# Kernel optimization log

Hardware: AMD Instinct MI355X
Metric: run time of the kernel (lower is better)

The kernel has to match this reference:

```python
import math
import jax
import jax.numpy as jnp
from jax import lax

D_MODEL = 1024
BATCH = 1
SEQ = 16384
DEPTH = 2

GRID_W = 64
CTX_LEN = 256
EPS = 1e-6
POOL_GROUPS = 4
POOL_WINDOWS = (2, 4, 8, 16)
POOL_WIDTH = D_MODEL // 4
POOL_GROUP_DIM = POOL_WIDTH // POOL_GROUPS
HEAD_DIM = 128
N_Q_HEADS = (D_MODEL - POOL_WIDTH) // HEAD_DIM
N_KV_HEADS = 2
ATT_WIDTH = N_Q_HEADS * HEAD_DIM
KV_WIDTH = N_KV_HEADS * HEAD_DIM
Q_BLOCK = 128
ROPE_THETA = 10000.0
ROPE_FREQS = HEAD_DIM // 4
EVEN_SPLITS = (POOL_WIDTH, 2 * POOL_WIDTH, 2 * POOL_WIDTH + ATT_WIDTH,
               2 * POOL_WIDTH + ATT_WIDTH + KV_WIDTH, 2 * POOL_WIDTH + ATT_WIDTH + 2 * KV_WIDTH)
EVEN_IN = 2 * POOL_WIDTH + 2 * ATT_WIDTH + 2 * KV_WIDTH
EVEN_MIX = POOL_WIDTH + ATT_WIDTH
HY_ORDER = 2
HY_WIDTH = 3 * D_MODEL // 4
HY_EMB = 33
HY_BANDS = (HY_EMB - 1) // 2
HY_HIDDEN = 64
HY_DECAY_TARGET = 1e-2
HY_FAST_DECAY = 0.3
HY_SLOW_DECAY = 1.5
FN_WIDTH = D_MODEL - HY_WIDTH
ODD_SPLITS = ((HY_ORDER + 1) * HY_WIDTH, (HY_ORDER + 2) * HY_WIDTH,
              (HY_ORDER + 2) * HY_WIDTH + FN_WIDTH)
ODD_IN = (HY_ORDER + 2) * HY_WIDTH + 2 * FN_WIDTH
ODD_MIX = HY_WIDTH + FN_WIDTH
N_EVEN = (DEPTH + 1) // 2
N_ODD = DEPTH // 2


def rmsnorm(x, g):
    xf = x.astype(jnp.float32)
    y = xf * lax.rsqrt(jnp.mean(xf * xf, axis=-1, keepdims=True) + EPS)
    return y.astype(x.dtype) * g


def modulation(cond, w_mod, b_mod):
    m = jax.nn.silu(cond) @ w_mod + b_mod
    return jnp.split(m, 3, axis=-1)


def to_heads(t, n_heads):
    return t.reshape(t.shape[:2] + (n_heads, HEAD_DIM))


def axial_rope_tables(row_idx, col_idx):
    inv_freq = ROPE_THETA ** (-jnp.arange(ROPE_FREQS, dtype=jnp.float32) / ROPE_FREQS)
    ang = jnp.stack([row_idx[:, None] * inv_freq, col_idx[:, None] * inv_freq], axis=1)
    ang = ang[:, None, :, None, :]
    return jnp.cos(ang), jnp.sin(ang)


def apply_rope(x, cos, sin):
    xr = x.reshape(x.shape[:-1] + (2, 2, ROPE_FREQS)).astype(jnp.float32)
    rot = jnp.concatenate([-xr[..., 1:, :], xr[..., :1, :]], axis=-2)
    return (xr * cos + rot * sin).astype(x.dtype).reshape(x.shape)


def blocked_attention(q, k, v):
    b, lq, hq, dh = q.shape
    hkv = k.shape[2]
    grp = hq // hkv
    nb = lq // Q_BLOCK
    qb = q.reshape(b, nb, Q_BLOCK, hkv, grp, dh).transpose(1, 0, 2, 3, 4, 5)
    scale = dh ** -0.5

    def one_block(qblk):
        s = jnp.einsum('bqhgd,bkhd->bhgqk', qblk, k, preferred_element_type=jnp.float32) * scale
        p = jax.nn.softmax(s, axis=-1).astype(v.dtype)
        return jnp.einsum('bhgqk,bkhd->bqhgd', p, v)

    o = lax.map(one_block, qb)
    return o.transpose(1, 0, 2, 3, 4, 5).reshape(b, lq, hq * dh)


def pool_mixer(u, w_grp, scale):
    b, L, _ = u.shape
    ug = u.reshape(b, L, POOL_GROUPS, POOL_GROUP_DIM).astype(jnp.float32)
    cs = jnp.concatenate([jnp.zeros((b, 1, POOL_GROUPS, POOL_GROUP_DIM), jnp.float32),
                          jnp.cumsum(ug, axis=1)], axis=1)
    t = jnp.arange(L)
    outs = []
    for gi, w in enumerate(POOL_WINDOWS):
        lo = jnp.clip(t - w // 2, 0, L)
        hi = jnp.clip(t + w // 2, 0, L)
        csg = cs[:, :, gi]
        win_sum = jnp.take(csg, hi, axis=1) - jnp.take(csg, lo, axis=1)
        cnt = (hi - lo).astype(jnp.float32)[None, :, None]
        outs.append(win_sum / cnt - ug[:, :, gi])
    d = jnp.stack(outs, axis=2).astype(u.dtype)
    y = jnp.einsum('blgc,gcd->blgd', d, w_grp)
    return y.reshape(b, L, POOL_WIDTH) * scale


def even_mix(a_val, a_gate, q, b_gate, k_all, v_all, pool_w, pool_scale, w_out):
    ya = pool_mixer(a_val, pool_w, pool_scale)
    yb = blocked_attention(q, k_all, v_all)
    y = jnp.concatenate([ya * jax.nn.silu(a_gate), yb * jax.nn.silu(b_gate)], axis=-1)
    return y @ w_out


def short_conv3(u, w, b):
    up = jnp.pad(u, ((0, 0), (1, 1), (0, 0)))
    return up[:, :-2] * w[0] + up[:, 1:-1] * w[1] + up[:, 2:] * w[2] + b


def hyena_filters(L, w1, b1, w2, b2, w3, freq):
    f32 = jnp.float32
    t = jnp.linspace(0.0, 1.0, L, dtype=f32)[:, None]
    w = 2.0 * math.pi * jnp.arange(L, dtype=f32)[:, None] / L
    f = jnp.linspace(1e-4, HY_BANDS - 1, HY_BANDS, dtype=f32)[None, :]
    emb = jnp.concatenate([t, jnp.cos(f * w), -jnp.sin(f * w)], axis=-1)
    fr = freq.astype(f32)
    hdn = jnp.sin(fr * (emb @ w1.astype(f32) + b1.astype(f32)))
    hdn = jnp.sin(fr * (hdn @ w2.astype(f32) + b2.astype(f32)))
    h = (hdn @ w3.astype(f32)).reshape(L, HY_ORDER, 2, HY_WIDTH)
    max_decay = math.log(HY_DECAY_TARGET) / HY_FAST_DECAY
    min_decay = math.log(HY_DECAY_TARGET) / HY_SLOW_DECAY
    deltas = jnp.linspace(min_decay, max_decay, HY_WIDTH, dtype=f32)
    decay = jnp.exp(-t * jnp.abs(deltas))
    h = h * decay[:, None, None, :]
    h = h / (jnp.sum(jnp.abs(h), axis=(0, 2), keepdims=True) + EPS)
    zero = jnp.zeros((1, HY_ORDER, HY_WIDTH), f32)
    return jnp.concatenate([h[:, :, 0], zero, h[:0:-1, :, 1]], axis=0)


def fft_long_conv(z, kfull):
    L = z.shape[1]
    zf = jnp.fft.rfft(z, n=2 * L, axis=1)
    kf = jnp.fft.rfft(kfull, n=2 * L, axis=0)
    return jnp.fft.irfft(zf * kf[None], n=2 * L, axis=1)[:, :L]


def hyena_mixer(u, conv_w, conv_b, w1, b1, w2, b2, w3, freq, skip):
    L = u.shape[1]
    uc = short_conv3(u, conv_w, conv_b)
    v, x1, x2 = jnp.split(uc, HY_ORDER + 1, axis=-1)
    k = hyena_filters(L, w1, b1, w2, b2, w3, freq)
    z = v.astype(jnp.float32)
    for o, gate_o in enumerate((x1, x2)):
        z = gate_o.astype(jnp.float32) * (fft_long_conv(z, k[:, o]) + skip[o].astype(jnp.float32) * z)
    return z.astype(u.dtype)


def fourier_mixer(u, w):
    y = jnp.fft.fft2(u.astype(jnp.float32), axes=(1, 2), norm='ortho').real
    return y.astype(u.dtype) @ w


def odd_mix(h, w_in, w_out, fn_w, conv_w, conv_b, w1, b1, w2, b2, w3, freq, skip):
    hy_in, hy_gate, fn_in, fn_gate = jnp.split(h @ w_in, ODD_SPLITS, axis=-1)
    yc = hyena_mixer(hy_in, conv_w, conv_b, w1, b1, w2, b2, w3, freq, skip)
    yd = fourier_mixer(fn_in, fn_w)
    y = jnp.concatenate([yc * jax.nn.silu(hy_gate), yd * jax.nn.silu(fn_gate)], axis=-1)
    return y @ w_out


def setup_inputs(seed: int = 0) -> dict:
    key = jax.random.key(seed)
    ks = jax.random.split(key, 26)

    def nrm(k, shape, s):
        return jax.random.normal(k, shape, jnp.float32) * s

    return {
        'x': nrm(ks[0], (BATCH, SEQ, D_MODEL), 1.0),
        'c': nrm(ks[1], (BATCH, D_MODEL), 1.0),
        'ctx': nrm(ks[2], (BATCH, CTX_LEN, D_MODEL), 1.0),
        'c_ctx': nrm(ks[3], (D_MODEL,), 1.0),
        'w_mod': nrm(ks[4], (DEPTH, D_MODEL, 3 * D_MODEL), 0.5 * D_MODEL ** -0.5),
        'b_mod': nrm(ks[5], (DEPTH, 3 * D_MODEL), 0.01),
        'norm_g': 1.0 + nrm(ks[6], (DEPTH, D_MODEL), 0.05),
        'ev_w_in': nrm(ks[7], (N_EVEN, D_MODEL, EVEN_IN), D_MODEL ** -0.5),
        'ev_w_out': nrm(ks[8], (N_EVEN, EVEN_MIX, D_MODEL), EVEN_MIX ** -0.5),
        'pool_w': nrm(ks[9], (N_EVEN, POOL_GROUPS, POOL_GROUP_DIM, POOL_GROUP_DIM), POOL_GROUP_DIM ** -0.5),
        'pool_scale': 1.0 + nrm(ks[10], (N_EVEN, POOL_WIDTH), 0.1),
        'q_norm_g': 1.0 + nrm(ks[11], (N_EVEN, HEAD_DIM), 0.05),
        'k_norm_g': 1.0 + nrm(ks[12], (N_EVEN, HEAD_DIM), 0.05),
        'od_w_in': nrm(ks[13], (N_ODD, D_MODEL, ODD_IN), D_MODEL ** -0.5),
        'od_w_out': nrm(ks[14], (N_ODD, ODD_MIX, D_MODEL), ODD_MIX ** -0.5),
        'hy_conv_w': nrm(ks[15], (N_ODD, 3, (HY_ORDER + 1) * HY_WIDTH), 3 ** -0.5),
        'hy_conv_b': nrm(ks[16], (N_ODD, (HY_ORDER + 1) * HY_WIDTH), 0.01),
        'hy_w1': nrm(ks[17], (N_ODD, HY_EMB, HY_HIDDEN), HY_EMB ** -0.5),
        'hy_b1': nrm(ks[18], (N_ODD, HY_HIDDEN), 0.1),
        'hy_w2': nrm(ks[19], (N_ODD, HY_HIDDEN, HY_HIDDEN), HY_HIDDEN ** -0.5),
        'hy_b2': nrm(ks[20], (N_ODD, HY_HIDDEN), 0.1),
        'hy_w3': nrm(ks[21], (N_ODD, HY_HIDDEN, HY_ORDER * 2 * HY_WIDTH), HY_HIDDEN ** -0.5),
        'hy_freq': 1.0 + nrm(ks[22], (N_ODD, HY_HIDDEN), 0.1),
        'hy_skip': nrm(ks[23], (N_ODD, HY_ORDER, HY_WIDTH), 1.0),
        'fn_w': nrm(ks[24], (N_ODD, FN_WIDTH, FN_WIDTH), FN_WIDTH ** -0.5),
        'final_g': 1.0 + nrm(ks[25], (D_MODEL,), 0.05),
    }


def reference(x, c, ctx, c_ctx, w_mod, b_mod, norm_g, ev_w_in, ev_w_out, pool_w, pool_scale,
              q_norm_g, k_norm_g, od_w_in, od_w_out, hy_conv_w, hy_conv_b, hy_w1, hy_b1, hy_w2, hy_b2,
              hy_w3, hy_freq, hy_skip, fn_w, final_g):
    n_tok = x.shape[1]
    rows = n_tok // GRID_W
    row_idx = jnp.broadcast_to(jnp.arange(rows, dtype=jnp.float32)[:, None], (rows, GRID_W)).reshape(-1)
    col_idx = jnp.broadcast_to(jnp.arange(GRID_W, dtype=jnp.float32)[None, :], (rows, GRID_W)).reshape(-1)
    cos, sin = axial_rope_tables(row_idx, col_idx)

    for i in range(DEPTH):
        li = i // 2
        is_even = i % 2 == 0
        ctx_needed = any(j % 2 == 0 for j in range(i + 1, DEPTH))
        shift, scale, gate = modulation(c[:, None, :], w_mod[i], b_mod[i])
        h = rmsnorm(x, norm_g[i]) * (1 + scale) + shift
        if is_even or ctx_needed:
            cshift, cscale, cgate = modulation(c_ctx[None, None, :], w_mod[i], b_mod[i])
            hc = rmsnorm(ctx, norm_g[i]) * (1 + cscale) + cshift
        if is_even:
            w_in = ev_w_in[li]
            a_val, a_gate, q, k, v, b_gate = jnp.split(h @ w_in, EVEN_SPLITS, axis=-1)
            q = apply_rope(rmsnorm(to_heads(q, N_Q_HEADS), q_norm_g[li]), cos, sin)
            k = apply_rope(rmsnorm(to_heads(k, N_KV_HEADS), k_norm_g[li]), cos, sin)
            if ctx_needed:
                ca_val, ca_gate, cq, ck, cv, cb_gate = jnp.split(hc @ w_in, EVEN_SPLITS, axis=-1)
            else:
                ck, cv = jnp.split(hc @ w_in[:, EVEN_SPLITS[2]:EVEN_SPLITS[4]], 2, axis=-1)
            ck = rmsnorm(to_heads(ck, N_KV_HEADS), k_norm_g[li])
            cv = to_heads(cv, N_KV_HEADS)
            k_all = jnp.concatenate([ck, k], axis=1)
            v_all = jnp.concatenate([cv, to_heads(v, N_KV_HEADS)], axis=1)
            y = even_mix(a_val, a_gate, q, b_gate, k_all, v_all, pool_w[li], pool_scale[li], ev_w_out[li])
            if ctx_needed:
                cq = rmsnorm(to_heads(cq, N_Q_HEADS), q_norm_g[li])
                yc = even_mix(ca_val, ca_gate, cq, cb_gate, ck, cv, pool_w[li], pool_scale[li], ev_w_out[li])
                ctx = ctx + cgate * yc
# ... rest of the reference not shown
```

## Files before the change

kernel.hip:

```cpp
#include <hip/hip_runtime.h>
#include <hip/hip_bf16.h>
#include <hip/hip_cooperative_groups.h>
#include <cstdio>
#include <cstdint>
namespace cg = cooperative_groups;

#ifndef MK_FUSE_NORM
#define MK_FUSE_NORM 0
#endif
#ifndef MK_MULTI
#define MK_MULTI 0
#endif

constexpr int L = 16384, DM = 1024, CTX = 256, LK = L + CTX;
constexpr int NPH = 12;
constexpr float EPS = 1e-6f;
constexpr size_t MiB = (size_t)1 << 20, KiB = 1024;
constexpr size_t WS_MOD = 0, WS_ROPE = 64 * KiB, WS_TW2 = 128 * KiB, WS_T = 256 * KiB, WS_PART = 768 * KiB;
constexpr size_t WS_WIN0 = 2 * MiB, WS_WOUT0 = 7 * MiB, WS_WIN1 = 9 * MiB, WS_WOUT1 = 17 * MiB, WS_W3T = 19 * MiB, WS_HD2B = 21 * MiB;
constexpr size_t WS_H = 30 * MiB, WS_AV = 63 * MiB, WS_AG = 79 * MiB, WS_Q = 87 * MiB, WS_K = 111 * MiB, WS_V = 120 * MiB, WS_BG = 129 * MiB;
constexpr size_t WS_BAR = 1600 * KiB; constexpr size_t WS_CNT = 1536 * KiB, WS_PARTIAL = 160 * MiB; constexpr size_t PARTIAL_FLOATS = 256 * 128 + 512;
constexpr size_t WS_H2 = MK_FUSE_NORM ? 63 * MiB : 30 * MiB;
constexpr size_t WS_P1T = 136 * MiB, WS_HT = 30 * MiB, WS_END = 256 * MiB;
constexpr int LDS_BYTES = 155648;
// ... 823 lines not shown
__device__ __forceinline__ float conv3_at(const bf16_t* __restrict__ row, int t, float w0, float w1, float w2, float b) {
  const unsigned tm = (unsigned)max(t - 1, 0), tp = (unsigned)min(t + 1, L - 1); float um = bf2f(row[tm]), up = bf2f(row[tp]); const float u0 = bf2f(row[(unsigned)t]);
  um = t > 0 ? um : 0.f; up = t < L - 1 ? up : 0.f;
  return w0 * um + w1 * u0 + w2 * up + b;
}


namespace mf {
typedef short bf16x8 __attribute__((ext_vector_type(8)));
typedef short bf16x4 __attribute__((ext_vector_type(4)));
constexpr int RS = 272, PL = 128 * RS;
constexpr int O_DRE = 0, O_DIM = PL, O_FRE = 2 * PL, O_FIM = 3 * PL, O_TWA = 4 * PL, O_TWB = 4 * PL + 1024, O_RED = 4 * PL + 2048;
__device__ __forceinline__ bf16x4 tr_rd(unsigned addr) { bf16x4 r; asm volatile("ds_read_b64_tr_b16 %0, %1" : "=&v"(r) : "v"(addr) : "memory"); return r; }
__device__ __forceinline__ bf16x8 negv(bf16x8 v) { u32x4 t = __builtin_bit_cast(u32x4, v); t.x ^= 0x80008000u; t.y ^= 0x80008000u; t.z ^= 0x80008000u; t.w ^= 0x80008000u; return __builtin_bit_cast(bf16x8, t); }
__device__ __forceinline__ bf16x8 cat(bf16x4 a, bf16x4 b) { return (bf16x8){a[0], a[1], a[2], a[3], b[0], b[1], b[2], b[3]}; }
__device__ __forceinline__ float2 twid(const char* lds, int idx, bool inv) {
  const float2 ta = ((const float2*)(lds + O_TWA))[idx >> 7], tb = ((const float2*)(lds + O_TWB))[idx & 127];
  float2 w = make_float2(ta.x * tb.x - ta.y * tb.y, ta.x * tb.y + ta.y * tb.x); if (inv) w.y = -w.y; return w;
}
template <bool INV, bool TW, int OUT>
__device__ __forceinline__ void dft_cols(char* lds, const float2* __restrict__ TW2, int tid) {
  const int lane = tid & 63, w = tid >> 6, g = lane >> 4, n16 = lane & 15, q = n16 >> 2, p = lane & 3;
  const unsigned base = (unsigned)(uintptr_t)lds;
  bf16x8 bre[4], bim[4];
  { bf16x4 t0[4], t1[4], u0[4], u1[4];
#pragma unroll
    for (int ks = 0; ks < 4; ++ks) { const unsigned a0 = base + RS * (32 * ks + 8 * g + q) + 16 * (2 * w + (p >> 1)) + 8 * (p & 1), a1 = a0 + 4 * RS;
      t0[ks] = tr_rd(a0 + O_DRE); t1[ks] = tr_rd(a1 + O_DRE); u0[ks] = tr_rd(a0 + O_DIM); u1[ks] = tr_rd(a1 + O_DIM); }
    asm volatile("s_waitcnt lgkmcnt(0)" ::: "memory"); __builtin_amdgcn_sched_barrier(0);
#pragma unroll
    for (int ks = 0; ks < 4; ++ks) { bre[ks] = cat(t0[ks], t1[ks]); bim[ks] = cat(u0[ks], u1[ks]); } }
  if (OUT != 0) __syncthreads();
  bf16x8 x2[4], x3[4];
#pragma unroll
  for (int ks = 0; ks < 4; ++ks) { x2[ks] = INV ? bim[ks] : negv(bim[ks]); x3[ks] = INV ? negv(bre[ks]) : bre[ks]; }
#pragma unroll 2
  for (int rb = 0; rb < 8; ++rb) {
    f32x4 dre = {0.f, 0.f, 0.f, 0.f}, dim = {0.f, 0.f, 0.f, 0.f};
    const char* fr = lds + O_FRE + RS * (n16 + 16 * rb) + 16 * g; const char* fi = fr + PL;
#pragma unroll
    for (int ks = 0; ks < 4; ++ks) { const bf16x8 afr = *(const bf16x8*)(fr + 64 * ks), afi = *(const bf16x8*)(fi + 64 * ks);
      dre = __builtin_amdgcn_mfma_f32_16x16x32_bf16(bre[ks], afr, dre, 0, 0, 0); dre = __builtin_amdgcn_mfma_f32_16x16x32_bf16(x2[ks], afi, dre, 0, 0, 0);
      if (OUT != 1) { dim = __builtin_amdgcn_mfma_f32_16x16x32_bf16(bim[ks], afr, dim, 0, 0, 0); dim = __builtin_amdgcn_mfma_f32_16x16x32_bf16(x3[ks], afi, dim, 0, 0, 0); } }
    const int row = 16 * rb + n16, c0 = 16 * w + 4 * g;
    float vr[4], vi[4];
#pragma unroll
    for (int r = 0; r < 4; ++r) { vr[r] = dre[r]; vi[r] = dim[r];
      if (TW) { const float2 t = twid(lds, row * (c0 + r), INV); const float a = vr[r] * t.x - vi[r] * t.y, b = vr[r] * t.y + vi[r] * t.x; vr[r] = a; vi[r] = b; } }
    if (OUT == 0) { u32x2 wr_, wi_; wr_.x = pk2(vr[0], vr[1]); wr_.y = pk2(vr[2], vr[3]); wi_.x = pk2(vi[0], vi[1]); wi_.y = pk2(vi[2], vi[3]);
      *(u32x2*)(lds + O_DRE + RS * row + 2 * c0) = wr_; *(u32x2*)(lds + O_DIM + RS * row + 2 * c0) = wi_; }
    else if (OUT == 1) { *(f32x4*)((float*)lds + 128 * row + c0) = (f32x4){vr[0], vr[1], vr[2], vr[3]}; }
    else { const f32x4 ta = *(const f32x4*)(TW2 + 128 * row + c0), tb = *(const f32x4*)(TW2 + 128 * row + c0 + 2);
      *(f32x4*)((float*)lds + 128 * row + c0) = (f32x4){vr[0] * ta.x + vi[0] * ta.y, vr[1] * ta.z + vi[1] * ta.w, vr[2] * tb.x + vi[2] * tb.y, vr[3] * tb.z + vi[3] * tb.w}; }
  }
  __syncthreads();
}
template <bool INV, bool TW>
__device__ __forceinline__ void dft_rows(char* lds, int tid) {
  const int lane = tid & 63, w = tid >> 6, g = lane >> 4, n16 = lane & 15;
  bf16x8 are[4], aim[4], x2[4], x3[4];
  { const char* pr = lds + O_DRE + RS * (n16 + 16 * w) + 16 * g; const char* pi = pr + PL;
#pragma unroll
    for (int ks = 0; ks < 4; ++ks) { are[ks] = *(const bf16x8*)(pr + 64 * ks); aim[ks] = *(const bf16x8*)(pi + 64 * ks); x2[ks] = INV ? aim[ks] : negv(aim[ks]); x3[ks] = INV ? negv(are[ks]) : are[ks]; } }
#pragma unroll 2
  for (int cbk = 0; cbk < 8; ++cbk) {
    f32x4 dre = {0.f, 0.f, 0.f, 0.f}, dim = {0.f, 0.f, 0.f, 0.f};
    const char* fr = lds + O_FRE + RS * (n16 + 16 * cbk) + 16 * g; const char* fi = fr + PL;
#pragma unroll
    for (int ks = 0; ks < 4; ++ks) { const bf16x8 bfr = *(const bf16x8*)(fr + 64 * ks), bfi = *(const bf16x8*)(fi + 64 * ks);
      dre = __builtin_amdgcn_mfma_f32_16x16x32_bf16(bfr, are[ks], dre, 0, 0, 0); dre = __builtin_amdgcn_mfma_f32_16x16x32_bf16(bfi, x2[ks], dre, 0, 0, 0);
      dim = __builtin_amdgcn_mfma_f32_16x16x32_bf16(bfi, x3[ks], dim, 0, 0, 0); dim = __builtin_amdgcn_mfma_f32_16x16x32_bf16(bfr, aim[ks], dim, 0, 0, 0); }
    const int row = 16 * w + n16, c0 = 16 * cbk + 4 * g;
    float vr[4], vi[4];
#pragma unroll
    for (int r = 0; r < 4; ++r) { vr[r] = dre[r]; vi[r] = dim[r];
      if (TW) { const float2 t = twid(lds, row * (c0 + r), INV); const float a = vr[r] * t.x - vi[r] * t.y, b = vr[r] * t.y + vi[r] * t.x; vr[r] = a; vi[r] = b; } }
    u32x2 wr_, wi_; wr_.x = pk2(vr[0], vr[1]); wr_.y = pk2(vr[2], vr[3]); wi_.x = pk2(vi[0], vi[1]); wi_.y = pk2(vi[2], vi[3]);
    *(u32x2*)(lds + O_DRE + RS * row + 2 * c0) = wr_; *(u32x2*)(lds + O_DIM + RS * row + 2 * c0) = wi_;
  }
  __syncthreads();
}
template <bool ODD>
__device__ __forceinline__ void pointwise(char* lds, int tid) {
#pragma unroll 1
  for (int j = 0; j < (ODD ? 16 : 17); ++j) {
    const int pq = j * 512 + tid;
    int k1, k2, q1, q2; bool act = true;
    if (ODD) { k1 = pq >> 7; k2 = pq & 127; q1 = 127 - k1; q2 = 127 - k2; }
    else if (pq < 8064) { k1 = 1 + (pq >> 7); k2 = pq & 127; q1 = 128 - k1; q2 = 127 - k2; }
    else if (pq < 8192) { k1 = 0; k2 = pq - 8064; q1 = 0; q2 = (128 - k2) & 127; act = k2 <= q2; }
    else if (pq < 8320) { k1 = 64; k2 = pq - 8192; q1 = 64; q2 = 127 - k2; act = k2 <= q2; }
    else { k1 = k2 = q1 = q2 = 0; act = false; }
    if (act) {
      bf16_t* r0 = (bf16_t*)(lds + O_DRE + RS * k1 + 2 * k2); bf16_t* i0 = (bf16_t*)(lds + O_DIM + RS * k1 + 2 * k2);
      bf16_t* r1 = (bf16_t*)(lds + O_DRE + RS * q1 + 2 * q2); bf16_t* i1 = (bf16_t*)(lds + O_DIM + RS * q1 + 2 * q2);
      const float cx = bf2f(*r0), cy = bf2f(*i0), dx = bf2f(*r1), dy = bf2f(*i1);
      const float zx = 0.5f * (cx + dx), zy = 0.5f * (cy - dy), kx = 0.5f * (cy + dy), ky = -0.5f * (cx - dx);
      const float yx = zx * kx - zy * ky, yy = zx * ky + zy * kx;
      *r0 = (bf16_t)f2bf(yx); *i0 = (bf16_t)f2bf(yy); *r1 = (bf16_t)f2bf(yx); *i1 = (bf16_t)f2bf(-yy);
    }
  }
  __syncthreads();
}
}

__device__ __forceinline__ void conv3_pair(const bf16_t* __restrict__ row, int n0, float w0, float w1, float w2, float b, float& o0, float& o1) {
  const unsigned pr = *(const unsigned*)(row + (unsigned)n0); const float u0 = __uint_as_float(pr << 16), u1 = __uint_as_float(pr & 0xffff0000u);
  float um = bf2f(row[(unsigned)max(n0 - 1, 0)]), up = bf2f(row[(unsigned)min(n0 + 2, L - 1)]); um = n0 > 0 ? um : 0.f; up = (n0 + 2 < L) ? up : 0.f;
  o0 = w0 * um + w1 * u0 + w2 * u1 + b; o1 = w0 * u0 + w1 * u1 + w2 * up + b;
}
__device__ __forceinline__ void hyena_mfma_items(const Args& a, char* lds, int tid) {
  bf16_t* P1T = (bf16_t*)(a.ws + WS_P1T); const bf16_t* HT = (const bf16_t*)(a.ws + WS_HT);
  const float2* TW2 = (const float2*)(a.ws + WS_TW2);
  float* red = (float*)(lds + mf::O_RED); float* outf = (float*)lds;
  for (int idx = tid; idx < 16384; idx += 512) { const int r = idx >> 7, c = idx & 127, m = (r * c) & 127; float s, co; sincospif((float)m / 64.f, &s, &co);
    *(bf16_t*)(lds + mf::O_FRE + mf::RS * r + 2 * c) = (bf16_t)f2bf(co); *(bf16_t*)(lds + mf::O_FIM + mf::RS * r + 2 * c) = (bf16_t)f2bf(-s); }
  if (tid < 128) { float s, co; sincospif((float)tid / 64.f, &s, &co); ((float2*)(lds + mf::O_TWA))[tid] = make_float2(co, -s); ((float2*)(lds + mf::O_TWB))[tid] = TW2[2 * tid]; }
  __syncthreads();
  const float* cw = a.in[15]; const float* cbias = a.in[16]; const float* skip = a.in[23];
#ifndef HY_PROBE
#define HY_PROBE 0
#endif
#pragma unroll 1
  for (int pass = HY_PROBE ? 0 : 1; pass < 2; ++pass)
  for (int item = blockIdx.x; item < (pass ? 768 : 256); item += gridDim.x) {
    asm volatile("" : "+v"(tid));
    const int c = item;
    const float ad = fabsf(-3.0701134573f + (-15.350567286f + 3.0701134573f) * ((float)c * (1.f / 767.f))) * (1.f / 16383.f);
    const float dr1 = __expf(-ad);
    float z[32], acc[32];
    { const bf16_t* vr = P1T + (size_t)c * L; const float w0 = cw[c], w1 = cw[2304 + c], w2 = cw[4608 + c], b = cbias[c];
asm volatile("" : "+v"(tid));
#pragma unroll
      for (int jp = 0; jp < 16; ++jp) { if ((jp & 15) == 0) __builtin_amdgcn_sched_barrier(0); conv3_pair(vr, jp * 1024 + 2 * tid, w0, w1, w2, b, z[2 * jp], z[2 * jp + 1]); } }
#pragma unroll 1
    for (int o = 0; o < 2; ++o) {
      const bf16_t* hf = HT + (size_t)((o * 2 + 0) * 768 + c) * L; const bf16_t* hb = HT + (size_t)((o * 2 + 1) * 768 + c) * L;
      float ssum = 0.f; unsigned kst[16];
asm volatile("" : "+v"(tid));
#pragma unroll
      for (int jp = 0; jp < 16; ++jp) { if ((jp & 15) == 0) __builtin_amdgcn_sched_barrier(0); const int n0 = jp * 1024 + 2 * tid; const int nb0 = (L - n0) & (L - 1), nb1 = L - 1 - n0;
        const unsigned pf = *(const unsigned*)(hf + (unsigned)n0); const float e0 = __expf(-ad * (float)n0);
        const float f0 = __uint_as_float(pf << 16) * e0, f1 = __uint_as_float(pf & 0xffff0000u) * (e0 * dr1);
        float b0 = bf2f(hb[(unsigned)nb0]) * __expf(-ad * (float)nb0); const float b1 = bf2f(hb[(unsigned)nb1]) * __expf(-ad * (float)nb1);
        ssum += (fabsf(f0) + fabsf(b0)) + (fabsf(f1) + fabsf(b1)); b0 = n0 ? b0 : 0.f; const int off = mf::RS * (n0 >> 7) + 2 * (n0 & 127);
        *(unsigned*)(lds + mf::O_DRE + off) = pk2(z[2 * jp], z[2 * jp + 1]); *(unsigned*)(lds + mf::O_DIM + off) = pk2(f0 + b0, f1 + b1); kst[jp] = pk2(f0 - b0, f1 - b1); }
      ssum = wave_sum(ssum); if ((tid & 63) == 0) red[tid >> 6] = ssum;
      __syncthreads();
      const float nrm = EPS + ((red[0] + red[1]) + (red[2] + red[3])) + ((red[4] + red[5]) + (red[6] + red[7]));
      mf::dft_cols<false, true, 0>(lds, TW2, tid); mf::dft_rows<false, false>(lds, tid); mf::pointwise<false>(lds, tid);
      mf::dft_rows<true, true>(lds, tid); mf::dft_cols<true, false, 1>(lds, TW2, tid);
asm volatile("" : "+v"(tid));
#pragma unroll
      for (int jp = 0; jp < 16; ++jp) { if ((jp & 15) == 0) __builtin_amdgcn_sched_barrier(0); const float2 v = *(const float2*)(outf + jp * 1024 + 2 * tid); acc[2 * jp] = v.x; acc[2 * jp + 1] = v.y; }
      __syncthreads();
asm volatile("" : "+v"(tid));
#pragma unroll
      for (int jp = 0; jp < 16; ++jp) { if ((jp & 15) == 0) __builtin_amdgcn_sched_barrier(0); const int n0 = jp * 1024 + 2 * tid;
        const float k0 = __uint_as_float(kst[jp] << 16), k1 = __uint_as_float(kst[jp] & 0xffff0000u); const f32x4 w = *(const f32x4*)(TW2 + n0);
        const int off = mf::RS * (n0 >> 7) + 2 * (n0 & 127);
        *(unsigned*)(lds + mf::O_DRE + off) = pk2(z[2 * jp] * w.x - k0 * w.y, z[2 * jp + 1] * w.z - k1 * w.w);
        *(unsigned*)(lds + mf::O_DIM + off) = pk2(z[2 * jp] * w.y + k0 * w.x, z[2 * jp + 1] * w.w + k1 * w.z); }
      __syncthreads();
      mf::dft_cols<false, true, 0>(lds, TW2, tid); mf::dft_rows<false, false>(lds, tid); mf::pointwise<true>(lds, tid);
      mf::dft_rows<true, true>(lds, tid); mf::dft_cols<true, false, 2>(lds, TW2, tid);
      const bf16_t* gr = P1T + (size_t)((o + 1) * 768 + c) * L; const int gc = (o + 1) * 768 + c;
      const float w0 = cw[gc], w1 = cw[2304 + gc], w2 = cw[4608 + gc], b = cbias[gc], sk = skip[o * 768 + c], sc = (1.f / 32768.f) / nrm;
asm volatile("" : "+v"(tid));
#pragma unroll
      for (int jp = 0; jp < 16; ++jp) { if ((jp & 15) == 0) __builtin_amdgcn_sched_barrier(0); const int n0 = jp * 1024 + 2 * tid; const float2 v = *(const float2*)(outf + n0);
        float g0, g1; conv3_pair(gr, n0, w0, w1, w2, b, g0, g1);
        z[2 * jp] = g0 * ((acc[2 * jp] + v.x) * sc + sk * z[2 * jp]); z[2 * jp + 1] = g1 * ((acc[2 * jp + 1] + v.y) * sc + sk * z[2 * jp + 1]); }
      __syncthreads();
    }
    { const bf16_t* gt = P1T + (size_t)(2304 + c) * L; bf16_t* orow = pass ? P1T + (size_t)c * L : (bf16_t*)(a.ws + 126 * MiB) + (size_t)c * L;
asm volatile("" : "+v"(tid));
#pragma unroll
      for (int jp = 0; jp < 16; ++jp) { if ((jp & 15) == 0) __builtin_amdgcn_sched_barrier(0); const int n0 = jp * 1024 + 2 * tid; const unsigned pg = *(const unsigned*)(gt + (unsigned)n0);
        *(unsigned*)(orow + (unsigned)n0) = pk2(z[2 * jp] * __uint_as_float(pg << 16), z[2 * jp + 1] * __uint_as_float(pg & 0xffff0000u)); } }
#ifdef HY_EXTRA
    __syncthreads();
    for (int xr = 0; xr < HY_EXTRA; ++xr) { mf::dft_cols<false, true, 0>(lds, TW2, tid); mf::dft_rows<false, false>(lds, tid); mf::pointwise<false>(lds, tid); mf::dft_rows<true, true>(lds, tid); mf::dft_cols<true, false, 1>(lds, TW2, tid); }
#endif
  }
}

__device__ __forceinline__ void hyena_fourier_phase(const Args& a, char* lds, int tid) {
  float2* cb = (float2*)lds; float2* twL = (float2*)(lds + 135168); float* red = (float*)(lds + 135168 + 16384);
  bf16_t* P1T = (bf16_t*)(a.ws + WS_P1T); const bf16_t* HT = (const bf16_t*)(a.ws + WS_HT);
  const float2* TW2 = (const float2*)(a.ws + WS_TW2);
  for (int i = tid; i < 2048; i += 512) twL[i] = TW2[2 * i];
  __syncthreads();
  const float* cw = a.in[15]; const float* cbias = a.in[16]; const float* skip = a.in[23];
#ifndef HY_MFMA
#define HY_MFMA 1
#endif
  for (int item = (HY_MFMA ? 768 : 0) + blockIdx.x; item < 1024; item += gridDim.x) {
    asm volatile("" : "+v"(tid));
    if (item < 768) {
      const int c = item;
      const float ad = fabsf(-3.0701134573f + (-15.350567286f + 3.0701134573f) * ((float)c * (1.f / 767.f))) * (1.f / 16383.f);
      float z[32], acc[32];
      { const bf16_t* vr = P1T + (size_t)c * L; const float w0 = cw[c], w1 = cw[2304 + c], w2 = cw[4608 + c], b = cbias[c];
asm volatile("" : "+v"(tid));
#pragma unroll
        for (int j = 0; j < 32; ++j) { if ((j & 15) == 0) __builtin_amdgcn_sched_barrier(0); z[j] = conv3_at(vr, j * 512 + tid, w0, w1, w2, b); } }
#pragma unroll 1
      for (int o = 0; o < 2; ++o) {
        const bf16_t* hf = HT + (size_t)((o * 2 + 0) * 768 + c) * L; const bf16_t* hb = HT + (size_t)((o * 2 + 1) * 768 + c) * L;
        float ssum = 0.f;
asm volatile("" : "+v"(tid));
#pragma unroll
        for (int j = 0; j < 32; ++j) { if ((j & 15) == 0) __builtin_amdgcn_sched_barrier(0); const int n = j * 512 + tid; const int nb = (L - n) & (L - 1); const float f = bf2f(hf[(unsigned)n]) * __expf(-ad * (float)n); float b = bf2f(hb[(unsigned)nb]) * __expf(-ad * (float)nb);
          ssum += fabsf(f) + fabsf(b); b = n ? b : 0.f; cb[PADI(n)] = make_float2(z[j], f + b); }
        ssum = wave_sum(ssum); if ((tid & 63) == 0) red[tid >> 6] = ssum;
        __syncthreads();
        const float nrm = EPS + ((red[0] + red[1]) + (red[2] + red[3])) + ((red[4] + red[5]) + (red[6] + red[7]));
        fft_fwd(cb, twL, tid); fft_pointwise<false>(cb, tid); fft_inv(cb, twL, tid);
asm volatile("" : "+v"(tid));
#pragma unroll
        for (int j = 0; j < 32; ++j) { if ((j & 15) == 0) __builtin_amdgcn_sched_barrier(0); acc[j] = cb[PADI(j * 512 + tid)].x; }
        __syncthreads();
asm volatile("" : "+v"(tid));
#pragma unroll
        for (int j = 0; j < 32; ++j) { if ((j & 15) == 0) __builtin_amdgcn_sched_barrier(0); const int n = j * 512 + tid; const int nb = (L - n) & (L - 1); const float f = bf2f(hf[(unsigned)n]) * __expf(-ad * (float)n); float b = bf2f(hb[(unsigned)nb]) * __expf(-ad * (float)nb); b = n ? b : 0.f; const float kk = f - b; const float2 w = TW2[n];
          cb[PADI(n)] = make_float2(z[j] * w.x - kk * w.y, z[j] * w.y + kk * w.x); }
        __syncthreads();
        fft_fwd(cb, twL, tid); fft_pointwise<true>(cb, tid); fft_inv(cb, twL, tid);
        const bf16_t* gr = P1T + (size_t)((o + 1) * 768 + c) * L; const int gc = (o + 1) * 768 + c;
        const float w0 = cw[gc], w1 = cw[2304 + gc], w2 = cw[4608 + gc], b = cbias[gc], sk = skip[o * 768 + c], sc = (1.f / 32768.f) / nrm;
asm volatile("" : "+v"(tid));
#pragma unroll
        for (int j = 0; j < 32; ++j) { if ((j & 15) == 0) __builtin_amdgcn_sched_barrier(0); const int n = j * 512 + tid; const float2 r = cb[PADI(n)], w = TW2[n];
          const float cv = (acc[j] + r.x * w.x + r.y * w.y) * sc;
          z[j] = conv3_at(gr, n, w0, w1, w2, b) * (cv + sk * z[j]); }
        __syncthreads();
      }
      { const bf16_t* gt = P1T + (size_t)(2304 + c) * L; bf16_t* orow = P1T + (size_t)c * L;
asm volatile("" : "+v"(tid));
#pragma unroll
        for (int j = 0; j < 32; ++j) { if ((j & 15) == 0) __builtin_amdgcn_sched_barrier(0); const int n = j * 512 + tid; orow[n] = (bf16_t)f2bf(z[j] * bf2f(gt[n])); } }
#ifdef HY_EXTRA
      __syncthreads();
      for (int xr = 0; xr < 2; ++xr) { fft_fwd(cb, twL, tid); fft_pointwise<false>(cb, tid); fft_inv(cb, twL, tid); fft_fwd(cb, twL, tid); fft_pointwise<true>(cb, tid); fft_inv(cb, twL, tid); }
#endif
    } else {
      const int k = item - 768;
      const bf16_t* ar = P1T + (size_t)(3072 + k) * L; const bf16_t* ai = P1T + (size_t)(3328 + k) * L; const bf16_t* gt = P1T + (size_t)(3584 + k) * L;
asm volatile("" : "+v"(tid));
#pragma unroll
      for (int j = 0; j < 32; ++j) { if ((j & 15) == 0) __builtin_amdgcn_sched_barrier(0); const int n = j * 512 + tid; cb[PADI(n)] = make_float2(bf2f(ar[n]), bf2f(ai[n])); }
      __syncthreads();
      fft_fwd(cb, twL, tid);
      bf16_t* orow = P1T + (size_t)(3072 + k) * L;
asm volatile("" : "+v"(tid));
#pragma unroll
      for (int j = 0; j < 32; ++j) { if ((j & 15) == 0) __builtin_amdgcn_sched_barrier(0); const int n = j * 512 + tid; const int p = (int)(__brev((unsigned)n) >> 18); orow[n] = (bf16_t)f2bf(cb[PADI(p)].x * bf2f(gt[n])); }
      __syncthreads();
    }
  }
#if HY_MFMA
  __syncthreads();
  hyena_mfma_items(a, lds, tid);
#endif
}

__device__ __forceinline__ void transpose_phase(const bf16_t* __restrict__ P1T, bf16_t* __restrict__ MIX, char* lds, int tid) {
  bf16_t* tl = (bf16_t*)lds;
  for (int item = blockIdx.x; item < 16 * 256; item += gridDim.x) {
    const int ct = item & 15, tt = item >> 4, c0 = ct * 64, t0 = tt * 64;
    { const int ch = tid >> 3, tq = (tid & 7) * 8; const int srow = (c0 + ch) < 768 ? (c0 + ch) : (3072 + c0 + ch - 768);
      *(u32x4*)(tl + ch * 72 + tq) = *(const u32x4*)(P1T + (size_t)srow * L + t0 + tq); }
    __syncthreads();
    { const int tok = tid >> 3, cq = (tid & 7) * 8; unsigned short v[8];
#pragma unroll
      for (int e = 0; e < 8; ++e) v[e] = tl[(cq + e) * 72 + tok];
      u32x4 w; w.x = v[0] | ((unsigned)v[1] << 16); w.y = v[2] | ((unsigned)v[3] << 16); w.z = v[4] | ((unsigned)v[5] << 16); w.w = v[6] | ((unsigned)v[7] << 16);
      *(u32x4*)(MIX + (size_t)(t0 + tok) * 1024 + c0 + cq) = w; }
    __syncthreads();
  }
}

__device__ __forceinline__ void ht_phase(const bf16_t* __restrict__ W3T, const bf16_t* __restrict__ HD2, bf16_t* __restrict__ HT, int tid) {
  typedef short bf16x8 __attribute__((ext_vector_type(8)));
  typedef float f32x16 __attribute__((ext_vector_type(16)));
  const int lane = tid & 63, wid = tid >> 6, r32 = lane & 31, hi = lane >> 5;
  for (int item = blockIdx.x; item < 96 * 8; item += gridDim.x) {
    const int rb = item >> 3, tc = item & 7;
    bf16x8 af[4];
#pragma unroll
    for (int ks = 0; ks < 4; ++ks) af[ks] = *(const bf16x8*)(W3T + (size_t)(rb * 32 + r32) * 64 + ks * 16 + hi * 8);
#pragma unroll 2
    for (int tt = 0; tt < 8; ++tt) {
      const int t0 = tc * 2048 + wid * 256 + tt * 32;
      f32x16 acc = {};
#pragma unroll
      for (int ks = 0; ks < 4; ++ks) { const bf16x8 bfr = *(const bf16x8*)(HD2 + (size_t)(t0 + r32) * 64 + ks * 16 + hi * 8);
        acc = __builtin_amdgcn_mfma_f32_32x32x16_bf16(af[ks], bfr, acc, 0, 0, 0); }
#pragma unroll
      for (int r = 0; r < 16; ++r) { const int row = rb * 32 + (r & 3) + 8 * (r >> 2) + 4 * hi; HT[(size_t)row * L + t0 + r32] = (bf16_t)f2bf(acc[r]); }
    }
  }
}
__device__ __forceinline__ int lane_id_opaque() {
  int l; asm volatile("v_mbcnt_lo_u32_b32 %0, -1, 0\n\tv_mbcnt_hi_u32_b32 %0, -1, %0" : "=v"(l)); return l;
}
__global__ void __launch_bounds__(512, 2) mega_fwd(Args a) {
  extern __shared__ __attribute__((aligned(16))) unsigned char lds_raw[];
  const int wid_s = __builtin_amdgcn_readfirstlane((int)threadIdx.x >> 6);
#define MK_TID() (wid_s * 64 + lane_id_opaque())
  int tid;
  unsigned char* ws = a.ws;
  PG8_LAS unsigned char* ldsl = (PG8_LAS unsigned char*)lds_raw;
  float* xs = (float*)(lds_raw + XS_OFF);
  const float* MOD = (const float*)(ws + WS_MOD);
  const int lo = a.ph_lo, hi = a.ph_hi, G = gridDim.x, bc = blockIdx.x;
#ifndef MK_FUSE_NORM
#define MK_FUSE_NORM 0
#endif
  const bool fuse = MK_FUSE_NORM && (G == 256) && !MK_MULTI;
#ifndef PH_MASK
#define PH_MASK 0xFFF
#endif
#define IN(k) ((((PH_MASK) >> (k)) & 1) && lo <= (k) && (k) < hi)
#ifndef DBL_MASK
#define DBL_MASK 0
#endif
#define NREP(k) ((((DBL_MASK) >> (k)) & 1) ? 2 : 1)
  unsigned nbar = 0; unsigned* gbar = (unsigned*)(ws + WS_BAR);
  if (a.ph_hi < 0) cg::this_grid().sync();
#define SEAM(k) do { if (IN(k) && IN((k) + 1)) { ++nbar; __syncthreads(); if (MK_TID() == 0) { __threadfence(); __hip_atomic_fetch_add(gbar, 1u, __ATOMIC_RELAXED, __HIP_MEMORY_SCOPE_AGENT); \
      while (__hip_atomic_load(gbar, __ATOMIC_RELAXED, __HIP_MEMORY_SCOPE_AGENT) < nbar * (unsigned)G) __builtin_amdgcn_s_sleep(2); __threadfence(); } __syncthreads(); } } while (0)
  if (IN(0)) for (int rep = 0; rep < NREP(0); ++rep) { tid = MK_TID(); asm volatile("" : "+v"(tid)); p0_prep(a, (float*)lds_raw, tid); } SEAM(0);
  if (IN(1)) for (int rep = 0; rep < NREP(1); ++rep) { tid = MK_TID(); asm volatile("" : "+v"(tid)); rows_norm_mod(a.in[0], a.in[2], CTX, LK, a.in[6], MOD, MOD + 3072, (bf16_t*)(ws + WS_H), tid); } SEAM(1);
  if (IN(2)) for (int rep = 0; rep < NREP(2); ++rep) { tid = MK_TID(); asm volatile("" : "+v"(tid));
    pg8::Gemm g; g.A = (const bf16_t*)(ws + WS_H); g.Bt = (const bf16_t*)(ws + WS_WIN0); g.M = LK; g.N = 2560; g.K = 1024;
    pg8::SchedIn0 S; S.G = G; S.c = bc;
    pg8::EpiIn0 E; E.AV = (float*)(ws + WS_AV); E.AG = (bf16_t*)(ws + WS_AG); E.Q = (bf16_t*)(ws + WS_Q); E.K = (bf16_t*)(ws + WS_K); E.V = (bf16_t*)(ws + WS_V); E.BG = (bf16_t*)(ws + WS_BG);
    E.qg = a.in[11]; E.kg = a.in[12]; E.rope = (const float2*)(ws + WS_ROPE); E.xs = xs;
    pg8::gemm_phase<pg8::EpiIn0, pg8::SchedIn0, true, false>(ldsl, g, S, E, tid);
    tid = MK_TID(); asm volatile("" : "+v"(tid));
    prep_queue(a, (unsigned*)(ws + WS_CNT) + 388 + rep, (volatile unsigned*)(lds_raw + 154000), (float*)lds_raw, tid);
  } SEAM(2);
  if (IN(3)) for (int rep = 0; rep < NREP(3); ++rep) { tid = MK_TID(); asm volatile("" : "+v"(tid));
    if (G == 256) {
      const int vb = ((bc & 7) >> 2) * 128 + (bc >> 3) * 4 + (bc & 3);
      const int kvh = vb >> 7, pk = (vb & 127) >> 1, side = vb & 1, cidx = vb >> 1;
      { const int w = 3 * pk + side, h = kvh * 3 + (w % 3), qb = w / 3;
        __syncthreads();
        attn::attn_dense_body<false>((const attn::bf16*)(ws + WS_Q) + (size_t)qb * 256 * 768 + h * 128, (const attn::bf16*)(ws + WS_K) + (size_t)kvh * LK * 128, (const attn::bf16*)(ws + WS_V) + (size_t)kvh * LK * 128,
                              (const bf16_t*)(ws + WS_BG) + (size_t)qb * 256 * 768 + h * 128, (bf16_t*)(ws + WS_H) + (size_t)qb * 256 * 1024 + 256 + h * 128, LK, (char*)lds_raw, nullptr, nullptr, nullptr, MK_TID()); }
      { const int w = 3 * pk + 2, h = kvh * 3 + (w % 3), qb = w / 3; const size_t koff = (size_t)side * (LK / 2) * 128;
        float* pbase = (float*)(ws + WS_PARTIAL) + (size_t)cidx * 2 * PARTIAL_FLOATS;
        __syncthreads();
        attn::attn_dense_body<true>((const attn::bf16*)(ws + WS_Q) + (size_t)qb * 256 * 768 + h * 128, (const attn::bf16*)(ws + WS_K) + koff + (size_t)kvh * LK * 128, (const attn::bf16*)(ws + WS_V) + koff + (size_t)kvh * LK * 128,
                              (const bf16_t*)(ws + WS_BG) + (size_t)qb * 256 * 768 + h * 128, (bf16_t*)(ws + WS_H) + (size_t)qb * 256 * 1024 + 256 + h * 128, LK / 2, (char*)lds_raw,
                              pbase + (size_t)side * PARTIAL_FLOATS, pbase + (size_t)(side ^ 1) * PARTIAL_FLOATS, (unsigned*)(ws + WS_CNT) + cidx, MK_TID()); }
    } else {
      for (int item = bc; item < 384; item += G) {
        const int h = item % 6, qb = item / 6, kvh = h / 3;
        __syncthreads();
        attn::attn_dense_body<false>((const attn::bf16*)(ws + WS_Q) + (size_t)qb * 256 * 768 + h * 128, (const attn::bf16*)(ws + WS_K) + (size_t)kvh * LK * 128, (const attn::bf16*)(ws + WS_V) + (size_t)kvh * LK * 128,
                              (const bf16_t*)(ws + WS_BG) + (size_t)qb * 256 * 768 + h * 128, (bf16_t*)(ws + WS_H) + (size_t)qb * 256 * 1024 + 256 + h * 128, LK, (char*)lds_raw, nullptr, nullptr, nullptr, MK_TID());
      }
    }
    tid = MK_TID(); asm volatile("" : "+v"(tid));
    pool_phase((const float*)(ws + WS_AV), (const bf16_t*)(ws + WS_AG), (bf16_t*)(ws + WS_H), (unsigned*)(ws + WS_CNT) + 384 + rep, (volatile unsigned*)(lds_raw + 70000), tid);
  } SEAM(3);
  if (IN(4)) for (int rep = 0; rep < NREP(4); ++rep) { tid = MK_TID(); asm volatile("" : "+v"(tid));
    pg8::Gemm g; g.A = (const bf16_t*)(ws + WS_H); g.Bt = (const bf16_t*)(ws + WS_WOUT0); g.M = L; g.N = 1024; g.K = 1024;
    pg8::SchedRow S; S.nN = 4; S.total = 256; S.G = G; S.c = bc;
    if (fuse) { pg8::EpiResNorm<2> E; E.base = a.in[0]; E.out = a.out; E.gate = MOD + 2048; E.g = a.in[6] + 1024; E.mod = MOD + 2 * 3072; E.H = (bf16_t*)(ws + WS_H2);
      E.psq = (float*)(ws + WS_PART); E.cnt = (unsigned*)(ws + WS_CNT) + 256; E.xs = xs;
      pg8::gemm_phase<pg8::EpiResNorm<2>, pg8::SchedRow, true, false>(ldsl, g, S, E, tid); }
    else { pg8::EpiRes E; E.base = a.in[0]; E.out = a.out; E.gate = MOD + 2048;
      pg8::gemm_phase<pg8::EpiRes, pg8::SchedRow, true, false>(ldsl, g, S, E, tid); }
  } SEAM(4);
  if (IN(5)) for (int rep = 0; rep < NREP(5); ++rep) { tid = MK_TID(); asm volatile("" : "+v"(tid)); if (!fuse) rows_norm_mod(a.out, a.out, 0, L, a.in[6] + 1024, MOD + 2 * 3072, MOD + 2 * 3072, (bf16_t*)(ws + WS_H2), tid); } SEAM(5);
  if (IN(6)) for (int rep = 0; rep < NREP(6); ++rep) { tid = MK_TID(); asm volatile("" : "+v"(tid));
    pg8::Gemm g; g.A = (const bf16_t*)(ws + WS_WIN1); g.Bt = (const bf16_t*)(ws + WS_H2); g.M = 3840; g.N = L; g.K = 1024;
    pg8::SchedCol S; S.nM = 15; S.total = 15 * 64; S.G = G; S.c = bc;
    pg8::EpiT E; E.O = (bf16_t*)(ws + WS_P1T); E.gated = 1;
    pg8::gemm_phase<pg8::EpiT, pg8::SchedCol, true, false>(ldsl, g, S, E, tid);
  } SEAM(6);
  if (IN(7)) for (int rep = 0; rep < NREP(7); ++rep) { tid = MK_TID(); asm volatile("" : "+v"(tid));
    ht_phase((const bf16_t*)(ws + WS_W3T), (const bf16_t*)(ws + WS_HD2B), (bf16_t*)(ws + WS_HT), tid);
  } SEAM(7);
  if (IN(8)) for (int rep = 0; rep < NREP(8); ++rep) { tid = MK_TID(); asm volatile("" : "+v"(tid)); hyena_fourier_phase(a, (char*)lds_raw, tid); } SEAM(8);
  if (IN(9)) for (int rep = 0; rep < NREP(9); ++rep) { tid = MK_TID(); asm volatile("" : "+v"(tid)); transpose_phase((const bf16_t*)(ws + WS_P1T), (bf16_t*)(ws + WS_H), (char*)lds_raw, tid); } SEAM(9);
  if (IN(10)) for (int rep = 0; rep < NREP(10); ++rep) { tid = MK_TID(); asm volatile("" : "+v"(tid));
    pg8::Gemm g; g.A = (const bf16_t*)(ws + WS_H); g.Bt = (const bf16_t*)(ws + WS_WOUT1); g.M = L; g.N = 1024; g.K = 1024;
    pg8::SchedRow S; S.nN = 4; S.total = 256; S.G = G; S.c = bc;
    if (fuse) { pg8::EpiResNorm<1> E; E.base = a.out; E.out = a.out; E.gate = MOD + 2 * 3072 + 2048; E.g = a.in[25]; E.mod = MOD; E.H = nullptr;
      E.psq = (float*)(ws + WS_PART) + 65536; E.cnt = (unsigned*)(ws + WS_CNT) + 320; E.xs = xs;
      pg8::gemm_phase<pg8::EpiResNorm<1>, pg8::SchedRow, true, false>(ldsl, g, S, E, tid); }
    else { pg8::EpiRes E; E.base = a.out; E.out = a.out; E.gate = MOD + 2 * 3072 + 2048;
      pg8::gemm_phase<pg8::EpiRes, pg8::SchedRow, true, false>(ldsl, g, S, E, tid); }
  } SEAM(10);
  if (IN(11)) for (int rep = 0; rep < NREP(11); ++rep) { tid = MK_TID(); asm volatile("" : "+v"(tid)); if (!fuse) rows_final(a.out, a.in[25], tid); }
#undef IN
#undef SEAM
}

extern "C" void kernel_launch(void* const* d_in, const int* in_sizes, int n_in, void* d_out, int out_size, void* d_ws, size_t ws_size, hipStream_t stream) {
  static int grid = 0;
  if (grid == 0) {
    if (n_in != 26 || in_sizes[0] != L * DM || out_size != L * DM || ws_size < WS_END) {
      fprintf(stderr, "kernel_launch: unexpected shapes: n_in %d in0 %d out %d ws %zu (need >= %zu)\n", n_in, n_in > 0 ? in_sizes[0] : -1, out_size, ws_size, (size_t)WS_END); grid = -1; return; }
    int dev = 0, cus = 0, per_cu = 0;
    if (hipGetDevice(&dev) != hipSuccess || hipDeviceGetAttribute(&cus, hipDeviceAttributeMultiprocessorCount, dev) != hipSuccess) { fprintf(stderr, "kernel_launch: device query failed\n"); grid = -1; return; }
    if (hipFuncSetAttribute((const void*)mega_fwd, hipFuncAttributeMaxDynamicSharedMemorySize, LDS_BYTES) != hipSuccess) { fprintf(stderr, "kernel_launch: hipFuncSetAttribute failed\n"); grid = -1; return; }
    if (hipOccupancyMaxActiveBlocksPerMultiprocessor(&per_cu, (const void*)mega_fwd, 512, LDS_BYTES) != hipSuccess || per_cu < 1) { fprintf(stderr, "kernel_launch: occupancy query says %d\n", per_cu); per_cu = 1; }
    (void)hipGetLastError();
    grid = cus * per_cu;
    fprintf(stderr, "kernel_launch: grid %d (cus %d x %d)\n", grid, cus, per_cu);
  }
  if (grid < 0) return;
  if (hipMemsetAsync((unsigned char*)d_ws + WS_BAR, 0, 256, stream) != hipSuccess) { fprintf(stderr, "kernel_launch: memset failed\n"); return; }
  Args a{};
  for (int i = 0; i < 26; ++i) a.in[i] = (const float*)d_in[i];
  a.out = (float*)d_out; a.ws = (unsigned char*)d_ws;
#if MK_MULTI
  for (int ph = 0; ph < NPH; ++ph) { a.ph_lo = ph; a.ph_hi = ph + 1; hipLaunchKernelGGL(mega_fwd, dim3(grid), dim3(512), LDS_BYTES, stream, a); }
#else
  a.ph_lo = 0; a.ph_hi = NPH;
  void* args[] = {&a};
  hipError_t e = hipLaunchCooperativeKernel((const void*)mega_fwd, dim3(grid), dim3(512), args, LDS_BYTES, stream);
  if (e != hipSuccess) fprintf(stderr, "kernel_launch: cooperative launch failed: %s (grid %d)\n", hipGetErrorString(e), grid);
#endif
}
```

Baseline: 2.394 ms.

## Replace flat grid barrier with hierarchical per-XCD barrier between phases

Swaps the single global atomic counter barrier at phase seams for a two-level barrier. Blocks first arrive on a counter for their own XCD, and only the last arriver per XCD touches the top-level counter. Per-XCD membership counts are discovered once at startup and cached in LDS. The aim is to cut cross-die atomic contention and polling traffic on the single barrier word. In exchange it adds setup cost, timeout/escape logic, a larger memset, and more complex memory-ordering paths.

```diff
diff --git a/kernel.hip b/kernel.hip
--- a/kernel.hip
+++ b/kernel.hip
@@ -1149,6 +1149,74 @@
     }
   }
 }
+#define LAS __attribute__((address_space(3)))
+#define XB_TMO      128
+#define XB_XCNT(j)  (256  + 64 * (j))
+#define XB_XSUB(j)  (1280 + 64 * (j))
+#define XB_XGEN(j)  (2304 + 64 * (j))
+#define XB_TOP      3328
+#define XB_TOPGEN   3392
+#define XCD_BAR_WORDS 3456
+#define XB_SPIN_CAP (1u << 18)
+
+__device__ __forceinline__ unsigned xb_ld(unsigned* p)              { return __hip_atomic_load(p, __ATOMIC_RELAXED, __HIP_MEMORY_SCOPE_AGENT); }
+__device__ __forceinline__ unsigned xb_add(unsigned* p, unsigned v) { return __hip_atomic_fetch_add(p, v, __ATOMIC_RELAXED, __HIP_MEMORY_SCOPE_AGENT); }
+__device__ __forceinline__ unsigned xb_xcc_id() { return (unsigned)__builtin_amdgcn_s_getreg((3 << 11) | 20) & 0xFu; }
+#define XB_SPIN(cond, bar) do { unsigned _sp = 0; while (cond) { __builtin_amdgcn_s_sleep(1); \
+    if ((++_sp & 255u) == 0u) { if (xb_ld(&(bar)[XB_TMO])) break; if (_sp > XB_SPIN_CAP) { atomicAdd(&(bar)[XB_TMO], 1u); break; } } } } while (0)
+
+struct XcdBarrier {
+    unsigned* bar; unsigned x;
+    volatile LAS unsigned* st;
+};
+
+__device__ __forceinline__ XcdBarrier xcd_barrier_post(unsigned* bar, volatile LAS unsigned* st, bool tid0) {
+    XcdBarrier b; b.bar = bar; b.x = xb_xcc_id(); b.st = st;
+    if (tid0) (void)xb_add(&bar[XB_XCNT(b.x)], 1u);
+    return b;
+}
+__device__ __forceinline__ void xcd_barrier_complete(unsigned* bar, unsigned x, unsigned& nloc, unsigned& nx) {
+    const unsigned G = gridDim.x * gridDim.y * gridDim.z;
+    unsigned sum, cnt, mine, sp = 0u;
+    for (;;) {
+        sum = 0u; cnt = 0u; mine = 0u;
+#pragma unroll
+        for (unsigned j = 0; j < 16; ++j) { const unsigned c = xb_ld(&bar[XB_XCNT(j)]); sum += c; cnt += (c > 0u) ? 1u : 0u; mine = (j == x) ? c : mine; }
+        if (sum == G) break;
+        __builtin_amdgcn_s_sleep(1);
+        if ((++sp & 255u) == 0u) { if (xb_ld(&bar[XB_TMO])) break; if (sp > XB_SPIN_CAP) { atomicAdd(&bar[XB_TMO], 1u); break; } }
+    }
+    nloc = mine > 0u ? mine : 1u; nx = cnt > 0u ? cnt : 1u;
+}
+
+__device__ __forceinline__ void xcd_barrier(const XcdBarrier& b, bool tid0) {
+    asm volatile("s_waitcnt vmcnt(0)" ::: "memory");
+    __syncthreads();
+    if (tid0) {
+        unsigned* bar = b.bar;
+        __builtin_amdgcn_s_waitcnt(0);
+        unsigned nloc = b.st[0], nx = b.st[1];
+        if (nloc == 0u) { xcd_barrier_complete(bar, b.x, nloc, nx); b.st[0] = nloc; b.st[1] = nx; }
+        const unsigned old = xb_add(&bar[XB_XSUB(b.x)], 1u);
+        const unsigned gen = old / nloc;
+        if (old + 1u == (gen + 1u) * nloc) {
+            __builtin_amdgcn_fence(__ATOMIC_RELEASE, "agent");
+            asm volatile("s_waitcnt vmcnt(0)" ::: "memory");
+            const unsigned og = xb_add(&bar[XB_TOP], 1u);
+            const unsigned tg = og / nx;
+            if (og + 1u == (tg + 1u) * nx) xb_add(&bar[XB_TOPGEN], 1u);
+            else XB_SPIN(xb_ld(&bar[XB_TOPGEN]) == tg, bar);
+            __builtin_amdgcn_fence(__ATOMIC_ACQUIRE, "agent");
+            xb_add(&bar[XB_XGEN(b.x)], 1u);
+            asm volatile("s_waitcnt vmcnt(0)" ::: "memory");
+        } else {
+            XB_SPIN(xb_ld(&bar[XB_XGEN(b.x)]) == gen, bar);
+            __builtin_amdgcn_fence(__ATOMIC_ACQUIRE, "agent");
+            asm volatile("s_waitcnt vmcnt(0)" ::: "memory");
+        }
+    }
+    __syncthreads();
+}
 __device__ __forceinline__ int lane_id_opaque() {
   int l; asm volatile("v_mbcnt_lo_u32_b32 %0, -1, 0\n\tv_mbcnt_hi_u32_b32 %0, -1, %0" : "=v"(l)); return l;
 }
@@ -1174,10 +1242,12 @@
 #define DBL_MASK 0
 #endif
 #define NREP(k) ((((DBL_MASK) >> (k)) & 1) ? 2 : 1)
-  unsigned nbar = 0; unsigned* gbar = (unsigned*)(ws + WS_BAR);
+  volatile LAS unsigned* xst = (volatile LAS unsigned*)((LAS unsigned char*)lds_raw + 155000);
+  if (MK_TID() == 0) { xst[0] = 0u; xst[1] = 0u; }
+  __syncthreads();
+  XcdBarrier xbar = xcd_barrier_post((unsigned*)(ws + WS_BAR), xst, MK_TID() == 0);
   if (a.ph_hi < 0) cg::this_grid().sync();
-#define SEAM(k) do { if (IN(k) && IN((k) + 1)) { ++nbar; __syncthreads(); if (MK_TID() == 0) { __threadfence(); __hip_atomic_fetch_add(gbar, 1u, __ATOMIC_RELAXED, __HIP_MEMORY_SCOPE_AGENT); \
-      while (__hip_atomic_load(gbar, __ATOMIC_RELAXED, __HIP_MEMORY_SCOPE_AGENT) < nbar * (unsigned)G) __builtin_amdgcn_s_sleep(2); __threadfence(); } __syncthreads(); } } while (0)
+#define SEAM(k) do { if (IN(k) && IN((k) + 1)) xcd_barrier(xbar, MK_TID() == 0); } while (0)
   if (IN(0)) for (int rep = 0; rep < NREP(0); ++rep) { tid = MK_TID(); asm volatile("" : "+v"(tid)); p0_prep(a, (float*)lds_raw, tid); } SEAM(0);
   if (IN(1)) for (int rep = 0; rep < NREP(1); ++rep) { tid = MK_TID(); asm volatile("" : "+v"(tid)); rows_norm_mod(a.in[0], a.in[2], CTX, LK, a.in[6], MOD, MOD + 3072, (bf16_t*)(ws + WS_H), tid); } SEAM(1);
   if (IN(2)) for (int rep = 0; rep < NREP(2); ++rep) { tid = MK_TID(); asm volatile("" : "+v"(tid));
@@ -1263,7 +1333,7 @@
     fprintf(stderr, "kernel_launch: grid %d (cus %d x %d)\n", grid, cus, per_cu);
   }
   if (grid < 0) return;
-  if (hipMemsetAsync((unsigned char*)d_ws + WS_BAR, 0, 256, stream) != hipSuccess) { fprintf(stderr, "kernel_launch: memset failed\n"); return; }
+  if (hipMemsetAsync((unsigned char*)d_ws + WS_BAR, 0, 16384, stream) != hipSuccess) { fprintf(stderr, "kernel_launch: memset failed\n"); return; }
   Args a{};
   for (int i = 0; i < 26; ++i) a.in[i] = (const float*)d_in[i];
   a.out = (float*)d_out; a.ws = (unsigned char*)d_ws;
```

New measurement: 2.182 ms. -8.8%, faster.
